# Kernel optimization log

Measured on AMD Instinct MI355X. Metric: run time of the kernel, lower is better.

The kernel has to match this reference:

```python
import math
import jax
import jax.numpy as jnp
from jax import lax

D_MODEL = 1024
BATCH = 8
SEQ = 8192
DEPTH = 2

GRID_W = 64
CTX_LEN = 256
GDN_HEADS = 8
GDN_DK = 128
GDN_DV = 128
GDN_QK = GDN_HEADS * GDN_DK
GDN_V = GDN_HEADS * GDN_DV
GDN_QKV = 2 * GDN_QK + GDN_V
SSM_INNER = 2 * D_MODEL
SSM_HEAD_DIM = 64
SSM_HEADS = SSM_INNER // SSM_HEAD_DIM
SSM_GROUPS = 8
SSM_HPG = SSM_HEADS // SSM_GROUPS
SSM_STATE = 128
SSM_GN = SSM_GROUPS * SSM_STATE
SSM_XBC = SSM_INNER + 2 * SSM_GN
CONV_K = 5
CHUNK = 64
D_FF = 4 * D_MODEL
DEEPNORM_ALPHA = (2 * DEPTH) ** 0.25
DEEPNORM_BETA = (8 * DEPTH) ** -0.25
LN_EPS = 1e-5
NORM_EPS = 1e-6
IN_SPLITS = (GDN_QKV, GDN_V, 2 * GDN_HEADS, 2 * GDN_HEADS, SSM_INNER, SSM_XBC, 2 * SSM_HEADS, D_MODEL, D_MODEL)
IN_DIM = sum(IN_SPLITS)


def split_cols(t):
    pts, acc = [], 0
    for s in IN_SPLITS[:-1]:
        acc += s
        pts.append(acc)
    return jnp.split(t, pts, axis=-1)


def layer_norm(t, g, b):
    tf = t.astype(jnp.float32)
    mu = jnp.mean(tf, -1, keepdims=True)
    var = jnp.mean(jnp.square(tf - mu), -1, keepdims=True)
    return ((tf - mu) * lax.rsqrt(var + LN_EPS)).astype(t.dtype) * g + b


def l2norm(t):
    return t * lax.rsqrt(jnp.sum(t * t, -1, keepdims=True) + NORM_EPS)


def dwconv(t, w):
    pad = w.shape[0] // 2
    L = t.shape[-2]
    tp = jnp.pad(t, [(0, 0)] * (t.ndim - 2) + [(pad, pad), (0, 0)])
    out = tp[..., 0:L, :] * w[0]
    for j in range(1, w.shape[0]):
        out = out + tp[..., j:j + L, :] * w[j]
    return out


def chunk_front(t, axis):
    n = t.shape[axis] // CHUNK
    t = t.reshape(t.shape[:axis] + (n, CHUNK) + t.shape[axis + 1:])
    return jnp.moveaxis(t, axis, 0)


def unchunk(t, axis):
    t = jnp.moveaxis(t, 0, axis)
    return t.reshape(t.shape[:axis] + (-1,) + t.shape[axis + 2:])


def mlp(h, w1, b1, w2, b2):
    return jnp.square(jax.nn.relu(h @ w1 + b1)) @ w2 + b2


def gdn_prep(qkv, a_raw, b_raw, A_log, dt_bias):
    Bsz, L, _ = qkv.shape
    qkv = qkv.astype(jnp.float32)

    def heads(t, d):
        return t.reshape(Bsz, L, GDN_HEADS, d).transpose(0, 2, 1, 3)

    q = l2norm(heads(qkv[..., :GDN_QK], GDN_DK)) * GDN_DK ** -0.5
    k = l2norm(heads(qkv[..., GDN_QK:2 * GDN_QK], GDN_DK))
    v = heads(qkv[..., 2 * GDN_QK:], GDN_DV)
    a = a_raw.astype(jnp.float32).reshape(Bsz, L, 2, GDN_HEADS)
    bt = b_raw.astype(jnp.float32).reshape(Bsz, L, 2, GDN_HEADS)
    g = (-jnp.exp(A_log.astype(jnp.float32)) * jax.nn.softplus(a + dt_bias.astype(jnp.float32))).transpose(2, 0, 3, 1)
    beta = jax.nn.sigmoid(bt).transpose(2, 0, 3, 1)
    return q, k, v, g, beta


def gdn_chunk_scan(q, k, v, g, beta, S0, with_out):
    strict = jnp.tril(jnp.ones((CHUNK, CHUNK), bool), -1)
    incl = jnp.tril(jnp.ones((CHUNK, CHUNK), bool))
    eye = jnp.eye(CHUNK, dtype=jnp.float32)
    xs = (chunk_front(q, 2), chunk_front(k, 2), chunk_front(v, 2), chunk_front(g, 2), chunk_front(beta, 2))

    def step(S, inp):
        qc, kc, vc, gc, bc = inp
        gcum = jnp.cumsum(gc, axis=-1)
        glast = gcum[..., -1:]
        diff = gcum[..., :, None] - gcum[..., None, :]
        kk = jnp.einsum('bhid,bhjd->bhij', kc, kc)
        a_mat = jnp.where(strict, bc[..., :, None] * kk * jnp.exp(jnp.where(strict, diff, 0.0)), 0.0)
        rhs = jnp.concatenate([(bc * jnp.exp(gcum))[..., None] * kc, bc[..., None] * vc], axis=-1)
        wu = lax.linalg.triangular_solve(eye + a_mat, rhs, left_side=True, lower=True, unit_diagonal=True)
        w_blk, u_blk = wu[..., :GDN_DK], wu[..., GDN_DK:]
        v_new = u_blk - jnp.einsum('bhck,bhkv->bhcv', w_blk, S)
        S_next = jnp.exp(glast)[..., None] * S + jnp.einsum('bhck,bhcv->bhkv', kc * jnp.exp(glast - gcum)[..., None], v_new)
        if not with_out:
            return S_next, None
        qk = jnp.where(incl, jnp.einsum('bhid,bhjd->bhij', qc, kc) * jnp.exp(jnp.where(incl, diff, 0.0)), 0.0)
        o = jnp.einsum('bhck,bhkv->bhcv', qc * jnp.exp(gcum)[..., None], S) + jnp.einsum('bhij,bhjv->bhiv', qk, v_new)
        return S_next, o

    S_final, o = lax.scan(step, S0, xs)
    return S_final, (unchunk(o, 2) if with_out else None)


def gdn_bidir(lat, ctx, with_ctx_out):
    q, k, v, g, beta = lat
    qc, kc, vc, gc, bc = ctx
    S0 = jnp.zeros((q.shape[0], GDN_HEADS, GDN_DK, GDN_DV), jnp.float32)
    f = lambda t: jnp.flip(t, axis=2)
    s_f, oc_f = gdn_chunk_scan(qc, kc, vc, gc[0], bc[0], S0, with_ctx_out)
    s_b, oc_b = gdn_chunk_scan(f(qc), f(kc), f(vc), f(gc[1]), f(bc[1]), S0, with_ctx_out)
    _, o_f = gdn_chunk_scan(q, k, v, g[0], beta[0], s_f, True)
    _, o_b = gdn_chunk_scan(f(q), f(k), f(v), f(g[1]), f(beta[1]), s_b, True)
    o = o_f + f(o_b)
    o_c = (oc_f + f(oc_b)) if with_ctx_out else None
    return o, o_c


def gdn_gated_norm(o, gate, w):
    o = jnp.swapaxes(o, 1, 2)
    o = o * lax.rsqrt(jnp.mean(o * o, -1, keepdims=True) + NORM_EPS)
    Bsz, L = o.shape[:2]
    return (o.astype(gate.dtype) * w * jax.nn.silu(gate.reshape(Bsz, L, GDN_HEADS, GDN_DV))).reshape(Bsz, L, GDN_V)


def ssm_prep(xbc, dt_raw, A_log, dt_bias):
    Bsz, L, _ = xbc.shape
    xbc = xbc.astype(jnp.float32)
    xs = xbc[..., :SSM_INNER].reshape(Bsz, L, SSM_GROUPS, SSM_HPG, SSM_HEAD_DIM)
    Bm = xbc[..., SSM_INNER:SSM_INNER + SSM_GN].reshape(Bsz, L, SSM_GROUPS, SSM_STATE)
    Cm = xbc[..., SSM_INNER + SSM_GN:].reshape(Bsz, L, SSM_GROUPS, SSM_STATE)
    dt = jax.nn.softplus(dt_raw.astype(jnp.float32).reshape(Bsz, L, 2, SSM_HEADS) + dt_bias.astype(jnp.float32))
    dt = jnp.moveaxis(dt, 2, 0).reshape(2, Bsz, L, SSM_GROUPS, SSM_HPG)
    a_neg = -jnp.exp(A_log.astype(jnp.float32)).reshape(2, SSM_GROUPS, SSM_HPG)
    return xs, dt, a_neg, Bm, Cm


def ssd_chunk_scan(x, dt, a_neg, Bm, Cm, S0, with_out):
    incl = jnp.tril(jnp.ones((CHUNK, CHUNK), bool))
    xs = (chunk_front(x * dt[..., None], 1), chunk_front(dt * a_neg, 1), chunk_front(Bm, 1), chunk_front(Cm, 1))

    def step(S, inp):
        xdt, la, bc, cc = inp
        gcum = jnp.cumsum(la, axis=1)
        glast = gcum[:, -1]
        S_next = jnp.exp(glast)[..., None, None] * S + jnp.einsum('bcgn,bcgh,bcghp->bghnp', bc, jnp.exp(glast[:, None] - gcum), xdt)
        if not with_out:
            return S_next, None
        gt = jnp.moveaxis(gcum, 1, -1)
        diff = gt[..., :, None] - gt[..., None, :]
        decay = jnp.where(incl, jnp.exp(jnp.where(incl, diff, 0.0)), 0.0)
        cb = jnp.einsum('bign,bjgn->bgij', cc, bc)
        y = jnp.einsum('bgij,bghij,bjghp->bighp', cb, decay, xdt) + jnp.einsum('bign,bigh,bghnp->bighp', cc, jnp.exp(gcum), S)
        return S_next, y

    S_final, y = lax.scan(step, S0, xs)
    return S_final, (unchunk(y, 1) if with_out else None)


def ssd_bidir(lat, ctx, a_neg, D_skip, with_ctx_out):
    x, dt, Bm, Cm = lat
    xc, dtc, Bc, Cc = ctx
    S0 = jnp.zeros((x.shape[0], SSM_GROUPS, SSM_HPG, SSM_STATE, SSM_HEAD_DIM), jnp.float32)
    f = lambda t: jnp.flip(t, axis=1)
    d = D_skip.astype(jnp.float32).reshape(SSM_GROUPS, SSM_HPG, 1)
    s_f, yc_f = ssd_chunk_scan(xc, dtc[0], a_neg[0], Bc, Cc, S0, with_ctx_out)
    s_b, yc_b = ssd_chunk_scan(f(xc), f(dtc[1]), a_neg[1], f(Bc), f(Cc), S0, with_ctx_out)
    _, y_f = ssd_chunk_scan(x, dt[0], a_neg[0], Bm, Cm, s_f, True)
    _, y_b = ssd_chunk_scan(f(x), f(dt[1]), a_neg[1], f(Bm), f(Cm), s_b, True)
    y = y_f + f(y_b) + d * x
    y_c = (yc_f + f(yc_b) + d * xc) if with_ctx_out else None
    return y, y_c


def ssm_gated_norm(y, z, w):
    t = y * jax.nn.silu(z.astype(jnp.float32))
    shp = t.shape
    t = t.reshape(shp[:-1] + (SSM_GROUPS, -1))
    t = t * lax.rsqrt(jnp.mean(t * t, -1, keepdims=True) + NORM_EPS)
    return t.reshape(shp).astype(z.dtype) * w


def raster_to_cols_grid(t, rows):
    Bsz, L, C = t.shape
    return t.reshape(Bsz, rows, GRID_W, C).transpose(0, 2, 1, 3)


def cols_to_raster(t, rows):
    Bsz, L, C = t.shape
    return t.reshape(Bsz, GRID_W, rows, C).transpose(0, 2, 1, 3).reshape(Bsz, L, C)


def mixer(h, hc, rows, w_in, gdn_conv_w, gdn_A_log, gdn_dt_bias, gdn_norm_w,
          ssm_conv_w, ssm_conv_b, ssm_A_log, ssm_dt_bias, ssm_D, ssm_norm_w,
          w_proj_gdn, w_proj_ssm, w_out, with_ctx_out):
    Bsz, L, _ = h.shape
    qkv, gout, a_raw, b_raw, z, xbc, dt_raw, gate_a, gate_b = split_cols(h @ w_in)
    qkv_c, gout_c, a_c, b_c, z_c, xbc_c, dt_c, gate_ac, gate_bc = split_cols(hc @ w_in)

    qkv = jax.nn.silu(dwconv(qkv.reshape(Bsz, rows, GRID_W, GDN_QKV), gdn_conv_w).reshape(Bsz, L, GDN_QKV))
    qkv_c = jax.nn.silu(dwconv(qkv_c, gdn_conv_w))
    o, o_c = gdn_bidir(gdn_prep(qkv, a_raw, b_raw, gdn_A_log, gdn_dt_bias),
                       gdn_prep(qkv_c, a_c, b_c, gdn_A_log, gdn_dt_bias), with_ctx_out)
    y_a = gdn_gated_norm(o, gout, gdn_norm_w)

    xbc = jax.nn.silu(dwconv(raster_to_cols_grid(xbc, rows), ssm_conv_w) + ssm_conv_b).reshape(Bsz, L, SSM_XBC)
    dt_cols = raster_to_cols_grid(dt_raw, rows).reshape(Bsz, L, 2 * SSM_HEADS)
# ... rest of the reference not shown
```

## Files before the change

kernel.hip:

```cpp
#include <hip/hip_runtime.h>
#include <hip/hip_cooperative_groups.h>
#include <cstdio>
namespace cg = cooperative_groups;

typedef unsigned short bf16_t;
typedef short bf16x8 __attribute__((ext_vector_type(8)));
typedef float f32x4 __attribute__((ext_vector_type(4)));
typedef float f32x2 __attribute__((ext_vector_type(2)));
typedef unsigned u32x4 __attribute__((ext_vector_type(4)));

constexpr int D = 1024, SEQ = 8192, LC = 256;
constexpr int G = 2, NGRP = 4;
constexpr int MLAT = G * SEQ, MCTX = G * LC, MG = MLAT + MCTX;
constexpr int IN_DIM = 12384, LDP = 12416;
constexpr int C_GOUT = 3072, C_A = 4096, C_B = 4112, C_Z = 4128, C_XBC = 6176, C_DT = 10272, C_GA = 10336, C_GB = 11360;
constexpr float DN_ALPHA = 1.4142135623730951f;

constexpr size_t SZ_WIN = (size_t)LDP * 1024 * 2;
constexpr size_t OFF_WIN = 0;
constexpr size_t OFF_WPG = OFF_WIN + SZ_WIN;
constexpr size_t OFF_WPS = OFF_WPG + 2097152;
constexpr size_t OFF_WOUT = OFF_WPS + 4194304;
constexpr size_t OFF_WFF1 = OFF_WOUT + 2097152;
constexpr size_t OFF_WFF2 = OFF_WFF1 + 8388608;
// ... 95 lines not shown
#pragma unroll
    for (int r = 0; r < 9; ++r) MODP[(((size_t)l * 16 + ks) * 9 + r) * 6144 + col] = acc[r];
  }
}
__device__ __forceinline__ void modfinal_phase(const Params& p) {
  const float* MODP = (const float*)(p.ws + OFF_MODP);
  float* MOD = (float*)(p.ws + OFF_MOD);
  for (int i = BIDX() * 256 + TIDX(); i < 2 * 9 * 6144; i += GDIM() * 256) {
    const int l = i / (9 * 6144), rem = i % (9 * 6144), col = rem % 6144;
    float s = p.b_mod[l * 6144 + col];
    for (int ks = 0; ks < 16; ++ks) s += MODP[((size_t)l * 16 + ks) * 9 * 6144 + rem];
    MOD[i] = s;
  }
}

__device__ __forceinline__ void modulate_phase(const Params& p, int l, int g) {
  const float* MOD = (const float*)(p.ws + OFF_MOD) + (size_t)l * 9 * 6144;
  bf16_t* H = (bf16_t*)(p.ws + OFF_H);
  for (int i = BIDX() * 256 + TIDX(); i < MG * 128; i += GDIM() * 256) {
    const int r = i >> 7, ch = (i & 127) * 8;
    const float* xr = xin_row(p, l, g, r) + ch;
    const float* m = MOD + (size_t)mod_row(g, r) * 6144;
    const float4 x0 = *(const float4*)xr, x1 = *(const float4*)(xr + 4);
    const float4 sh0 = *(const float4*)(m + ch), sh1 = *(const float4*)(m + ch + 4);
    const float4 sc0 = *(const float4*)(m + 1024 + ch), sc1 = *(const float4*)(m + 1024 + ch + 4);
    float f[8] = {x0.x * (1.f + sc0.x) + sh0.x, x0.y * (1.f + sc0.y) + sh0.y, x0.z * (1.f + sc0.z) + sh0.z, x0.w * (1.f + sc0.w) + sh0.w,
                  x1.x * (1.f + sc1.x) + sh1.x, x1.y * (1.f + sc1.y) + sh1.y, x1.z * (1.f + sc1.z) + sh1.z, x1.w * (1.f + sc1.w) + sh1.w};
    *(uint4*)(H + (size_t)r * D + ch) = pack8(f);
  }
}

struct Seg { const bf16_t* ap; const bf16_t* bp; int lda, ldb, nk; };

__device__ __forceinline__ bool tile_coord(int it, int nM, int nN, int& mt, int& nt) {
  const int nb = GDIM(), v = BIDX();
  long s;
  if ((nb & 7) == 0) { const int per = nb >> 3; s = (long)it * nb + (v & 7) * per + (v >> 3); } else s = (long)it * nb + v;
  if (s >= (long)nM * nN) return false;
  const int band = (int)(s / (8 * nN)), r = (int)(s - (long)band * 8 * nN);
  const int bsz = (nM - band * 8) < 8 ? (nM - band * 8) : 8;
  nt = r / bsz; mt = band * 8 + (r % bsz);
  return true;
}

#define ZERO_ACC(acc) { _Pragma("unroll") for (int i_ = 0; i_ < 4; ++i_) { _Pragma("unroll") for (int j_ = 0; j_ < 4; ++j_) acc[i_][j_] = (f32x4){0.f, 0.f, 0.f, 0.f}; } }
#define EPI_LOOP(...) { const int lane_ = TIDX() & 63, w_ = TIDX() >> 6; \
  _Pragma("unroll") for (int i_ = 0; i_ < 4; ++i_) { const int row = m0 + (w_ >> 1) * 64 + i_ * 16 + (lane_ & 15); \
  _Pragma("unroll") for (int j_ = 0; j_ < 4; ++j_) { const int col = n0 + (w_ & 1) * 64 + j_ * 16 + (lane_ >> 4) * 4; f32x4& v = acc[i_][j_]; __VA_ARGS__ } } }

template <class Prob>
__device__ __forceinline__ void gemm_stream(Prob& pr, bf16_t* sm) {
  const int tid = TIDX(), lane = tid & 63, w = tid >> 6, wr = w >> 1, wc = w & 1;
  const int lr = tid >> 3, lk = (tid & 7) * 8;
  const int fr = lane & 15, fq = lane >> 4;
  const int aoff = (wr * 64 + fr) * 72 + fq * 8, boff = 9216 + (wc * 64 + fr) * 72 + fq * 8;
  const int soff = lr * 72 + lk;
  Seg cur, nxt;
  if (!pr.seg(0, cur, lr, lk)) return;
  bool has_nxt = pr.seg(1, nxt, lr, lk);
  u32x4 r0a[4], r0b[4], r1a[4], r1b[4];
#pragma unroll
  for (int i = 0; i < 4; ++i) { r0a[i] = (u32x4){0u, 0u, 0u, 0u}; r0b[i] = r0a[i]; r1a[i] = r0a[i]; r1b[i] = r0a[i]; }
  f32x4 acc[4][4];
#define GS_LOAD(RA, RB, KT) { const int kt_ = (KT); const bf16_t* ap_ = nullptr; const bf16_t* bp_ = nullptr; int lda_ = 0, ldb_ = 0; bool ok_ = true; \
    if (kt_ < cur.nk) { ap_ = cur.ap + kt_ * 64; bp_ = cur.bp + kt_ * 64; lda_ = cur.lda; ldb_ = cur.ldb; } \
    else if (has_nxt) { ap_ = nxt.ap + (kt_ - cur.nk) * 64; bp_ = nxt.bp + (kt_ - cur.nk) * 64; lda_ = nxt.lda; ldb_ = nxt.ldb; } else ok_ = false; \
    if (ok_) { _Pragma("unroll") for (int i = 0; i < 4; ++i) { RA[i] = *(const u32x4*)(ap_ + (size_t)i * 32 * lda_); RB[i] = *(const u32x4*)(bp_ + (size_t)i * 32 * ldb_); } } }
#define GS_STORE(RA, RB, KT, STAGE) { if ((KT) < cur.nk || has_nxt) { bf16_t* st_ = (STAGE) + soff; \
    _Pragma("unroll") for (int i = 0; i < 4; ++i) { *(u32x4*)(st_ + i * 32 * 72) = RA[i]; *(u32x4*)(st_ + 9216 + i * 32 * 72) = RB[i]; } } }
#define GS_COMPUTE(STAGE) { const bf16_t* cs_ = (STAGE); _Pragma("unroll") for (int kk = 0; kk < 2; ++kk) { bf16x8 af[4], bfr[4]; \
    _Pragma("unroll") for (int i = 0; i < 4; ++i) { af[i] = *(const bf16x8*)(cs_ + aoff + i * 16 * 72 + kk * 32); bfr[i] = *(const bf16x8*)(cs_ + boff + i * 16 * 72 + kk * 32); } \
    _Pragma("unroll") for (int i = 0; i < 4; ++i) { _Pragma("unroll") for (int j = 0; j < 4; ++j) acc[i][j] = __builtin_amdgcn_mfma_f32_16x16x32_bf16(bfr[j], af[i], acc[i][j], 0, 0, 0); } } }
  GS_LOAD(r0a, r0b, 0)
  __syncthreads();
  GS_STORE(r0a, r0b, 0, sm)
  __syncthreads();
  GS_LOAD(r0a, r0b, 1)
  GS_LOAD(r1a, r1b, 2)
  for (int idx = 0;; ++idx) {
    pr.begin(idx, acc);
    for (int kt = 0; kt < cur.nk; kt += 2) {
      GS_COMPUTE(sm)
      GS_STORE(r0a, r0b, kt + 1, sm + 18432)
      GS_LOAD(r0a, r0b, kt + 3)
      __syncthreads();
      GS_COMPUTE(sm + 18432)
      GS_STORE(r1a, r1b, kt + 2, sm)
      GS_LOAD(r1a, r1b, kt + 4)
      __syncthreads();
    }
    pr.end(idx, acc);
    if (!has_nxt) break;
    cur = nxt; has_nxt = pr.seg(idx + 2, nxt, lr, lk);
  }
#undef GS_LOAD
#undef GS_STORE
#undef GS_COMPUTE
}

__device__ __forceinline__ void gemm_inproj_phase(const Params& p, bf16_t* sm) {
  struct Pr {
    const bf16_t* A; const bf16_t* W; bf16_t* P; int nM, nN;
    __device__ bool seg(int idx, Seg& s, int lr, int lk) const { int mt, nt; if (!tile_coord(idx, nM, nN, mt, nt)) return false;
      s.ap = A + (size_t)(mt * 128 + lr) * D + lk; s.bp = W + (size_t)(nt * 128 + lr) * D + lk; s.lda = D; s.ldb = D; s.nk = 16; return true; }
    __device__ void begin(int, f32x4 (&acc)[4][4]) const { ZERO_ACC(acc) }
    __device__ void end(int idx, f32x4 (&acc)[4][4]) const { int mt, nt; tile_coord(idx, nM, nN, mt, nt); const int m0 = mt * 128, n0 = nt * 128;
      EPI_LOOP({ uint2 o; o.x = pack2(v[0], v[1]); o.y = pack2(v[2], v[3]); *(uint2*)(P + (size_t)row * LDP + col) = o; }) }
  } pr{(const bf16_t*)(p.ws + OFF_H), (const bf16_t*)(p.ws + OFF_WIN), (bf16_t*)(p.ws + OFF_P), MG / 128, LDP / 128};
  gemm_stream(pr, sm);
}
__device__ __forceinline__ void gemm_proj_phase(const Params& p, int M, bf16_t* sm) {
  struct Pr {
    const bf16_t* YA; const bf16_t* YBn; const bf16_t* Wg; const bf16_t* Ws; const bf16_t* P; bf16_t* U; int nM, nN;
    __device__ bool seg(int idx, Seg& s, int lr, int lk) const { int mt, nt; if (!tile_coord(idx >> 1, nM, nN, mt, nt)) return false;
      if ((idx & 1) == 0) { s.ap = YA + (size_t)(mt * 128 + lr) * 1024 + lk; s.bp = Wg + (size_t)(nt * 128 + lr) * 1024 + lk; s.lda = 1024; s.ldb = 1024; s.nk = 16; }
      else { s.ap = YBn + (size_t)(mt * 128 + lr) * 2048 + lk; s.bp = Ws + (size_t)(nt * 128 + lr) * 2048 + lk; s.lda = 2048; s.ldb = 2048; s.nk = 32; }
      return true; }
    __device__ void begin(int idx, f32x4 (&acc)[4][4]) const { if ((idx & 1) == 0) ZERO_ACC(acc) }
    __device__ void end(int idx, f32x4 (&acc)[4][4]) const { int mt, nt; tile_coord(idx >> 1, nM, nN, mt, nt); const int m0 = mt * 128, n0 = nt * 128;
      if ((idx & 1) == 0) {
        EPI_LOOP({ const uint2 ga = *(const uint2*)(P + (size_t)row * LDP + C_GA + col); const uint2 gb = *(const uint2*)(P + (size_t)row * LDP + C_GB + col);
          v[0] *= (1.f + __expf(-lo16(gb.x))) / (1.f + __expf(-lo16(ga.x))); v[1] *= (1.f + __expf(-hi16(gb.x))) / (1.f + __expf(-hi16(ga.x)));
          v[2] *= (1.f + __expf(-lo16(gb.y))) / (1.f + __expf(-lo16(ga.y))); v[3] *= (1.f + __expf(-hi16(gb.y))) / (1.f + __expf(-hi16(ga.y))); })
      } else {
        EPI_LOOP({ const uint2 gb = *(const uint2*)(P + (size_t)row * LDP + C_GB + col);
          uint2 o; o.x = pack2(v[0] * sigmoidf_(lo16(gb.x)), v[1] * sigmoidf_(hi16(gb.x))); o.y = pack2(v[2] * sigmoidf_(lo16(gb.y)), v[3] * sigmoidf_(hi16(gb.y)));
          *(uint2*)(U + (size_t)row * D + col) = o; })
      } }
  } pr{(const bf16_t*)(p.ws + OFF_QKV), (const bf16_t*)(p.ws + OFF_QKV) + (size_t)MG * 1024, (const bf16_t*)(p.ws + OFF_WPG), (const bf16_t*)(p.ws + OFF_WPS),
       (const bf16_t*)(p.ws + OFF_P), (bf16_t*)(p.ws + OFF_H), M / 128, 8};
  gemm_stream(pr, sm);
}
__device__ __forceinline__ void gemm_wout_phase(const Params& p, int l, int g, int M, bf16_t* sm) {
  struct Pr {
    const Params& p; int l, g; const bf16_t* U; const bf16_t* W; const float* MOD; int nM, nN;
    __device__ bool seg(int idx, Seg& s, int lr, int lk) const { int mt, nt; if (!tile_coord(idx, nM, nN, mt, nt)) return false;
      s.ap = U + (size_t)(mt * 128 + lr) * D + lk; s.bp = W + (size_t)(nt * 128 + lr) * D + lk; s.lda = D; s.ldb = D; s.nk = 16; return true; }
    __device__ void begin(int, f32x4 (&acc)[4][4]) const { ZERO_ACC(acc) }
    __device__ void end(int idx, f32x4 (&acc)[4][4]) const { int mt, nt; tile_coord(idx, nM, nN, mt, nt); const int m0 = mt * 128, n0 = nt * 128;
      EPI_LOOP({ const float4 xr = *(const float4*)(xin_row(p, l, g, row) + col); const float4 g1 = *(const float4*)(MOD + (size_t)mod_row(g, row) * 6144 + 2048 + col);
        float4 o; o.x = DN_ALPHA * xr.x + g1.x * v[0]; o.y = DN_ALPHA * xr.y + g1.y * v[1]; o.z = DN_ALPHA * xr.z + g1.z * v[2]; o.w = DN_ALPHA * xr.w + g1.w * v[3];
// ... 282 lines not shown
  bf16_t* sT = sVbT + 32 * 40;
  bf16_t* sM = sT + 32 * 40;
  bf16_t* sXT = sM + 32 * 40;
  bf16_t* sVnT = sXT + 32 * 40;
  bf16_t* sST = sVnT + 32 * 40;
  float* sG = (float*)(sST + 32 * 136);
  const bf16_t* QKV = (const bf16_t*)(p.ws + OFF_QKV);
  const float* GBF = (const float*)(p.ws + OFF_GBF);
  const bf16_t* TMB = (const bf16_t*)(p.ws + OFF_TMB);
  bf16_t* OUT = (bf16_t*)(p.ws + (dir ? OFF_OB : OFF_OF));
  const int ltok = tid & 31, lp = tid >> 5;
  const size_t item0 = (size_t)((b_l * 8 + h) * 2 + dir) * 264;
  struct Stage { u32x4 k0, k1, q0, q1, v, tm; float g, be, gl; };
  Stage st0, st1;
  constexpr int NCH = (256 + 8192) / 32;
  auto gload = [&](Stage& st, int c) __attribute__((always_inline)) {
    const int s0 = (c < NCH ? c : NCH - 1) * 32;
    const size_t row = (size_t)gdn_rowof(b_l, dir, s0 + ltok);
    const bf16_t* src = QKV + row * 3072 + h * 128;
    st.k0 = *(const u32x4*)(src + 1024 + lp * 8); st.k1 = *(const u32x4*)(src + 1024 + (lp + 8) * 8);
    st.q0 = *(const u32x4*)(src + lp * 8); st.q1 = *(const u32x4*)(src + (lp + 8) * 8);
    st.v = *(const u32x4*)(src + 2048 + dvq * 32 + (lp & 3) * 8);
    st.tm = *(const u32x4*)(TMB + (item0 + (c < NCH ? c : NCH - 1)) * 2048 + (tid >> 7) * 1024 + ((tid & 127) >> 2) * 32 + (tid & 3) * 8);
    st.g = GBF[row * 32 + dir * 8 + h]; st.be = GBF[row * 32 + 16 + dir * 8 + h];
    st.gl = GBF[(size_t)gdn_rowof(b_l, dir, s0 + 31) * 32 + dir * 8 + h];
  };
  auto lstore = [&](const Stage& st) __attribute__((always_inline)) {
    const float skb = st.be * __expf(st.g), skd = __expf(st.gl - st.g);
    {
      float f[8]; uint4 o;
      f[0] = lo16(st.k0[0]); f[1] = hi16(st.k0[0]); f[2] = lo16(st.k0[1]); f[3] = hi16(st.k0[1]); f[4] = lo16(st.k0[2]); f[5] = hi16(st.k0[2]); f[6] = lo16(st.k0[3]); f[7] = hi16(st.k0[3]);
      bf16_t* t0 = sKdT + (lp * 8) * 40 + ltok;
#pragma unroll
      for (int e = 0; e < 8; ++e) t0[e * 40] = f2bf(f[e] * skd);
#pragma unroll
      for (int e = 0; e < 8; ++e) f[e] *= skb;
      o = pack8(f); *(uint4*)(sKb + ltok * 136 + lp * 8) = o;
      f[0] = lo16(st.k1[0]); f[1] = hi16(st.k1[0]); f[2] = lo16(st.k1[1]); f[3] = hi16(st.k1[1]); f[4] = lo16(st.k1[2]); f[5] = hi16(st.k1[2]); f[6] = lo16(st.k1[3]); f[7] = hi16(st.k1[3]);
      bf16_t* t1 = sKdT + ((lp + 8) * 8) * 40 + ltok;
#pragma unroll
      for (int e = 0; e < 8; ++e) t1[e * 40] = f2bf(f[e] * skd);
#pragma unroll
      for (int e = 0; e < 8; ++e) f[e] *= skb;
      o = pack8(f); *(uint4*)(sKb + ltok * 136 + (lp + 8) * 8) = o;
    }
    *(u32x4*)(sQ + ltok * 136 + lp * 8) = st.q0; *(u32x4*)(sQ + ltok * 136 + (lp + 8) * 8) = st.q1;
    if (tid < 128) {
      bf16_t* tv = sVbT + (lp * 8) * 40 + ltok;
#pragma unroll
      for (int e = 0; e < 4; ++e) { tv[(2 * e) * 40] = f2bf(lo16(st.v[e]) * st.be); tv[(2 * e + 1) * 40] = f2bf(hi16(st.v[e]) * st.be); }
      *(u32x4*)(sT + ((tid & 127) >> 2) * 40 + (tid & 3) * 8) = st.tm;
    } else {
      *(u32x4*)(sM + ((tid & 127) >> 2) * 40 + (tid & 3) * 8) = st.tm;
    }
    if (tid < 32) sG[tid] = st.g;
  };
  f32x4 S[4];
#pragma unroll
  for (int t = 0; t < 4; ++t) S[t] = (f32x4){0.f, 0.f, 0.f, 0.f};
  __syncthreads();
  for (int i = tid; i < 32 * 136 / 2; i += 256) ((unsigned*)sST)[i] = 0u;
  gload(st0, 0); lstore(st0);
  __syncthreads();
  gload(st0, 1); gload(st1, 2);
  auto body = [&](int c) __attribute__((always_inline)) {
    const int dv = ta * 16 + fr, i0 = tb * 16 + fq * 4;
    {
      f32x4 pr = (f32x4){0.f, 0.f, 0.f, 0.f};
#pragma unroll
      for (int ks = 0; ks < 4; ++ks) {
        const bf16x8 kb = *(const bf16x8*)(sKb + (tb * 16 + fr) * 136 + ks * 32 + fq * 8);
        const bf16x8 sf = *(const bf16x8*)(sST + (ta * 16 + fr) * 136 + ks * 32 + fq * 8);
        pr = __builtin_amdgcn_mfma_f32_16x16x32_bf16(kb, sf, pr, 0, 0, 0);
      }
      const uint2 vb = *(const uint2*)(sVbT + dv * 40 + i0);
      uint2 o; o.x = pack2(lo16(vb.x) - pr[0], hi16(vb.x) - pr[1]); o.y = pack2(lo16(vb.y) - pr[2], hi16(vb.y) - pr[3]);
      *(uint2*)(sXT + dv * 40 + i0) = o;
    }
    __syncthreads();
    {
      const bf16x8 tf = *(const bf16x8*)(sT + (tb * 16 + fr) * 40 + fq * 8);
      const bf16x8 xf = *(const bf16x8*)(sXT + (ta * 16 + fr) * 40 + fq * 8);
      const f32x4 vn = __builtin_amdgcn_mfma_f32_16x16x32_bf16(tf, xf, (f32x4){0.f, 0.f, 0.f, 0.f}, 0, 0, 0);
      uint2 o; o.x = pack2(vn[0], vn[1]); o.y = pack2(vn[2], vn[3]);
      *(uint2*)(sVnT + dv * 40 + i0) = o;
    }
    __syncthreads();
    const float eglast = __expf(sG[31]);
    {
      f32x4 oa = (f32x4){0.f, 0.f, 0.f, 0.f};
#pragma unroll
      for (int ks = 0; ks < 4; ++ks) {
        const bf16x8 qf = *(const bf16x8*)(sQ + (ta * 16 + fr) * 136 + ks * 32 + fq * 8);
        const bf16x8 sf = *(const bf16x8*)(sST + (tb * 16 + fr) * 136 + ks * 32 + fq * 8);
        oa = __builtin_amdgcn_mfma_f32_16x16x32_bf16(sf, qf, oa, 0, 0, 0);
      }
      const int i = ta * 16 + fr;
// ... 42 lines not shown
  bf16_t* sST = sM + 32 * 40;
  float* sG = (float*)(sST + 64 * 136);
  const bf16_t* XBC = (const bf16_t*)(p.ws + OFF_XBC);
  const float* DTF = (const float*)(p.ws + OFF_DTF);
  bf16_t* OUT = (bf16_t*)(p.ws + (dir ? OFF_YB : OFF_YF));
  const int ltok = tid & 31, lpart = tid >> 5;
  struct Stage { u32x4 b0, b1, c0, c1, x; float dt, g, gl; };
  Stage st0, st1;
  constexpr int NCH = (256 + 8192) / 32;
  auto gload = [&](Stage& st, int c) __attribute__((always_inline)) {
    const int s0 = (c < NCH ? c : NCH - 1) * 32;
    const size_t row = (size_t)ssd_rowof(b_l, dir, s0 + ltok);
    const bf16_t* xr = XBC + row * 4096;
    st.b0 = *(const u32x4*)(xr + 2048 + grp * 128 + lpart * 8);
    st.b1 = *(const u32x4*)(xr + 2048 + grp * 128 + (lpart + 8) * 8);
    st.c0 = *(const u32x4*)(xr + 3072 + grp * 128 + lpart * 8);
    st.c1 = *(const u32x4*)(xr + 3072 + grp * 128 + (lpart + 8) * 8);
    st.x = *(const u32x4*)(xr + head * 64 + lpart * 8);
    st.dt = DTF[row * 128 + dir * 32 + head];
    st.g = DTF[row * 128 + 64 + dir * 32 + head];
    st.gl = DTF[(size_t)ssd_rowof(b_l, dir, s0 + 31) * 128 + 64 + dir * 32 + head];
  };
  auto lstore = [&](const Stage& st) __attribute__((always_inline)) {
    *(u32x4*)(sB + ltok * 136 + lpart * 8) = st.b0;
    *(u32x4*)(sB + ltok * 136 + (lpart + 8) * 8) = st.b1;
    *(u32x4*)(sC + ltok * 136 + lpart * 8) = st.c0;
    *(u32x4*)(sC + ltok * 136 + (lpart + 8) * 8) = st.c1;
    const float wj = __expf(st.gl - st.g);
    bf16_t* t0 = sBT + (lpart * 8) * 40 + ltok;
    bf16_t* t1 = sBT + ((lpart + 8) * 8) * 40 + ltok;
    bf16_t* tx = sXT + (lpart * 8) * 40 + ltok;
#pragma unroll
    for (int e = 0; e < 4; ++e) {
      t0[(2 * e) * 40] = f2bf(lo16(st.b0[e]) * wj); t0[(2 * e + 1) * 40] = f2bf(hi16(st.b0[e]) * wj);
      t1[(2 * e) * 40] = f2bf(lo16(st.b1[e]) * wj); t1[(2 * e + 1) * 40] = f2bf(hi16(st.b1[e]) * wj);
      tx[(2 * e) * 40] = f2bf(lo16(st.x[e]) * st.dt); tx[(2 * e + 1) * 40] = f2bf(hi16(st.x[e]) * st.dt);
    }
    if (tid < 32) sG[tid] = st.g;
  };
  f32x4 S[8];
#pragma unroll
  for (int i = 0; i < 8; ++i) S[i] = (f32x4){0.f, 0.f, 0.f, 0.f};
  __syncthreads();
  for (int i = lane; i < 16 * 136 / 2; i += 64) ((unsigned*)(sST + w * 16 * 136))[i] = 0u;
  gload(st0, 0); lstore(st0);
  __syncthreads();
  gload(st0, 1); gload(st1, 2);
  auto body = [&](int c) __attribute__((always_inline)) {
    {
      const int ti = w >> 1, tj = w & 1;
      f32x4 cb = (f32x4){0.f, 0.f, 0.f, 0.f};
      if (tj <= ti) {
#pragma unroll
        for (int ks = 0; ks < 4; ++ks) {
          const bf16x8 af = *(const bf16x8*)(sC + (ti * 16 + fr) * 136 + ks * 32 + fq * 8);
          const bf16x8 bf = *(const bf16x8*)(sB + (tj * 16 + fr) * 136 + ks * 32 + fq * 8);
          cb = __builtin_amdgcn_mfma_f32_16x16x32_bf16(bf, af, cb, 0, 0, 0);
        }
      }
      const int i = ti * 16 + fr, j0 = tj * 16 + fq * 4;
      const float gi = sG[i];
      float m[4];
#pragma unroll
      for (int r = 0; r < 4; ++r) { const int j = j0 + r; const float gj = sG[j]; m[r] = (j <= i) ? cb[r] * __expf(gi - gj) : 0.f; }
      uint2 o; o.x = pack2(m[0], m[1]); o.y = pack2(m[2], m[3]);
      *(uint2*)(sM + i * 40 + j0) = o;
    }
    __syncthreads();
    const bf16x8 xfrag = *(const bf16x8*)(sXT + (w * 16 + fr) * 40 + fq * 8);
    const float eglast = __expf(sG[31]);
#pragma unroll
    for (int ti = 0; ti < 2; ++ti) {
      f32x4 y = (f32x4){0.f, 0.f, 0.f, 0.f};
#pragma unroll
      for (int ks = 0; ks < 4; ++ks) {
        const bf16x8 af = *(const bf16x8*)(sC + (ti * 16 + fr) * 136 + ks * 32 + fq * 8);
        const bf16x8 bf = *(const bf16x8*)(sST + (w * 16 + fr) * 136 + ks * 32 + fq * 8);
        y = __builtin_amdgcn_mfma_f32_16x16x32_bf16(bf, af, y, 0, 0, 0);
      }
      const int i = ti * 16 + fr;
      const float eg = __expf(sG[i]);
      y *= eg;
      const bf16x8 mf = *(const bf16x8*)(sM + i * 40 + fq * 8);
      y = __builtin_amdgcn_mfma_f32_16x16x32_bf16(xfrag, mf, y, 0, 0, 0);
      uint2 o; o.x = pack2(y[0], y[1]); o.y = pack2(y[2], y[3]);
      *(uint2*)(OUT + (size_t)ssd_rowof(b_l, dir, c * 32 + i) * 2048 + head * 64 + w * 16 + fq * 4) = o;
    }
#pragma unroll
    for (int tn = 0; tn < 8; ++tn) {
      const bf16x8 bf = *(const bf16x8*)(sBT + (tn * 16 + fr) * 40 + fq * 8);
      S[tn] *= eglast;
      S[tn] = __builtin_amdgcn_mfma_f32_16x16x32_bf16(bf, xfrag, S[tn], 0, 0, 0);
    }
#pragma unroll
    for (int tn = 0; tn < 8; ++tn) {
      uint2 o; o.x = pack2(S[tn][0], S[tn][1]); o.y = pack2(S[tn][2], S[tn][3]);
      *(uint2*)(sST + (w * 16 + fr) * 136 + tn * 16 + fq * 4) = o;
    }
    __syncthreads();
  };
  for (int c = 0; c < NCH; c += 2) {
    body(c);
    lstore(st0); gload(st0, c + 3);
    __syncthreads();
    body(c + 1);
    if (c + 2 < NCH) lstore(st1);
    gload(st1, c + 4);
    __syncthreads();
  }
}

__device__ __forceinline__ void scan_phase(const Params& p, unsigned char* sm) {
  for (int item = BIDX(); item < 256; item += GDIM()) {
    if (item < 128) gdn_chunk_item(p, item, sm); else ssd_chunk_item(p, item - 128, sm);
    __syncthreads();
  }
}

__device__ __forceinline__ void gnorm_phase(const Params& p, int l, int M) {
  const bf16_t* P = (const bf16_t*)(p.ws + OFF_P);
  const bf16_t* OF = (const bf16_t*)(p.ws + OFF_OF); const bf16_t* OB = (const bf16_t*)(p.ws + OFF_OB);
  const bf16_t* YF = (const bf16_t*)(p.ws + OFF_YF); const bf16_t* YB = (const bf16_t*)(p.ws + OFF_YB);
  const bf16_t* XBC = (const bf16_t*)(p.ws + OFF_XBC);
  bf16_t* YA = (bf16_t*)(p.ws + OFF_QKV); bf16_t* YBn = YA + (size_t)MG * 1024;
  const int gtid = BIDX() * 256 + TIDX(), gsz = GDIM() * 256;
  const float* nw = p.gdn_norm_w + l * 128;
  for (int idx = gtid; idx < M * 128; idx += gsz) {
    const int r = idx >> 7, c8 = (idx & 127) * 8;
    const uint4 a = *(const uint4*)(OF + (size_t)r * 1024 + c8), b = *(const uint4*)(OB + (size_t)r * 1024 + c8);
    const uint4 gt = *(const uint4*)(P + (size_t)r * LDP + C_GOUT + c8);
    float fa[8], fb[8], fg[8]; UNPACK8(a, fa); UNPACK8(b, fb); UNPACK8(gt, fg);
    float ss = 0.f;
#pragma unroll
    for (int e = 0; e < 8; ++e) { fa[e] += fb[e]; ss += fa[e] * fa[e]; }
    ss += __shfl_xor(ss, 1); ss += __shfl_xor(ss, 2); ss += __shfl_xor(ss, 4); ss += __shfl_xor(ss, 8);
    const float rs = rsqrtf(ss * (1.f / 128.f) + 1e-6f);
    const float4 w0 = *(const float4*)(nw + (c8 & 127)), w1 = *(const float4*)(nw + (c8 & 127) + 4);
    const float wv[8] = {w0.x, w0.y, w0.z, w0.w, w1.x, w1.y, w1.z, w1.w};
#pragma unroll
    for (int e = 0; e < 8; ++e) fa[e] = fa[e] * rs * wv[e] * siluf_(fg[e]);
    *(uint4*)(YA + (size_t)r * 1024 + c8) = pack8(fa);
  }
  const float* sw = p.ssm_norm_w + l * 2048; const float* Dk = p.ssm_D + l * 32;
  for (int idx = gtid; idx < M * 256; idx += gsz) {
    const int r = idx >> 8, c8 = (idx & 255) * 8;
    const uint4 a = *(const uint4*)(YF + (size_t)r * 2048 + c8), b = *(const uint4*)(YB + (size_t)r * 2048 + c8);
// ... 80 lines not shown
            asm volatile("s_waitcnt vmcnt(0)" ::: "memory");
        }
    }
    __syncthreads();
}

#ifndef STOP_AFTER
#define STOP_AFTER 0
#endif
#define SYNC() { xcd_barrier(xb); if (++nsync == STOP_AFTER) return; }
#define PH(CALL) { CALL; }
__global__ void __launch_bounds__(256, 2) mega(Params p) {
  cg::grid_group grid = cg::this_grid();
  int nsync = 0;
  __shared__ __attribute__((aligned(16))) unsigned char smem[SMEM_BYTES];
  __shared__ uint4 xb_words;
  if (threadIdx.x == 0) xb_words = make_uint4(0u, 0u, 0u, 0u);
  __syncthreads();
  XcdBarrier xb = xcd_barrier_post((unsigned*)(p.ws + OFF_BAR), (volatile LAS unsigned*)&xb_words);
  float* smf = (float*)smem; bf16_t* smh = (bf16_t*)smem;
  for (int l = 0; l < 2; ++l) {
    PH(transpose_phase(p.w_in + (size_t)l * 1024 * IN_DIM, (bf16_t*)(p.ws + OFF_WIN), 1024, IN_DIM, LDP, smf))
    PH(transpose_phase(p.w_proj_gdn + (size_t)l * 1024 * 1024, (bf16_t*)(p.ws + OFF_WPG), 1024, 1024, 1024, smf))
    PH(transpose_phase(p.w_proj_ssm + (size_t)l * 2048 * 1024, (bf16_t*)(p.ws + OFF_WPS), 2048, 1024, 1024, smf))
    PH(transpose_phase(p.w_out + (size_t)l * 1024 * 1024, (bf16_t*)(p.ws + OFF_WOUT), 1024, 1024, 1024, smf))
    PH(transpose_phase(p.w_ff1 + (size_t)l * 1024 * 4096, (bf16_t*)(p.ws + OFF_WFF1), 1024, 4096, 4096, smf))
    PH(transpose_phase(p.w_ff2 + (size_t)l * 4096 * 1024, (bf16_t*)(p.ws + OFF_WFF2), 4096, 1024, 1024, smf))
    if (l == 0) { PH(modpart_phase(p, smf)) grid.sync(); PH(modfinal_phase(p)) }
    SYNC();
    const bool last = (l == 1);
    const int Mpost = last ? MLAT : MG;
    for (int g = 0; g < NGRP; ++g) {
      PH(modulate_phase(p, l, g)) SYNC();
      PH(gemm_inproj_phase(p, smh)) SYNC();
      PH(conv_phase(p, l)) SYNC();
      PH(gdn_prep_phase(p, smem)) SYNC();
      PH(scan_phase(p, smem)) SYNC();
      PH(gnorm_phase(p, l, Mpost)) SYNC();
      PH(gemm_proj_phase(p, Mpost, smh)) SYNC();
      PH(gemm_wout_phase(p, l, g, Mpost, smh)) SYNC();
      PH(ln_phase(p, l, g, Mpost, p.ln1_g + l * D, p.ln1_b + l * D, true)) SYNC();
      PH(gemm_ff1_phase(p, l, Mpost, smh)) SYNC();
      PH(gemm_ff2_phase(p, l, g, Mpost, smh)) SYNC();
      PH(ln_phase(p, l, g, Mpost, p.ln2_g + l * D, p.ln2_b + l * D, false)) SYNC();
    }
  }
}

extern "C" void kernel_launch(void* const* d_in, const int* in_sizes, int n_in, void* d_out, int out_size, void* d_ws, size_t ws_size,
                              hipStream_t stream) {
  static int grid_blocks = 0;
  if (!grid_blocks) {
    int dev = 0, cus = 0, per_cu = 0;
    (void)hipGetDevice(&dev);
    (void)hipDeviceGetAttribute(&cus, hipDeviceAttributeMultiprocessorCount, dev);
    (void)hipOccupancyMaxActiveBlocksPerMultiprocessor(&per_cu, mega, 256, 0);
    if (per_cu > 2) per_cu = 2;
    grid_blocks = cus * per_cu;
    if (ws_size < WS_TOTAL) fprintf(stderr, "workspace too small: %zu < %zu\n", ws_size, WS_TOTAL);
  }
  Params p{};
  const float** pp = (const float**)&p;
  for (int i = 0; i < 28; ++i) pp[i] = (const float*)d_in[i];
  p.out = (float*)d_out;
  p.ws = (unsigned char*)d_ws;
  (void)hipMemsetAsync((unsigned char*)d_ws + OFF_BAR, 0, 16384, stream);
  void* args[] = {&p};
  hipError_t e = hipLaunchCooperativeKernel((void*)mega, dim3(grid_blocks), dim3(256), args, 0, stream);
  if (e != hipSuccess) fprintf(stderr, "cooperative launch failed: %s (grid %d)\n", hipGetErrorString(e), grid_blocks);
}
// ... 1 lines not shown
```

Baseline: 19.29 ms.

## Split in-projection GEMM and overlap its second part with the scan phase

The in-projection GEMM is split into two column-tile sets. The set needed by conv and scan runs first. The remaining tiles (gate/output columns used later) run concurrently with the chunked scan on spare blocks when the grid has at least 512 blocks, or serially after the scan otherwise. The change also removes branches in the GEMM load/store macros, adds scheduling barriers between prefetch loads, packs bf16 conversions in pairs for the transposed LDS writes, and vectorizes the gate reads in the SSD mask. It aims to fill idle blocks during the scan, which only has 256 work items. The cost is more complex scheduling, plus unconditional loads that read the current segment again when no next segment exists.

```diff
diff --git a/kernel.hip b/kernel.hip
--- a/kernel.hip
+++ b/kernel.hip
@@ -151,8 +151,7 @@
 
 struct Seg { const bf16_t* ap; const bf16_t* bp; int lda, ldb, nk; };
 
-__device__ __forceinline__ bool tile_coord(int it, int nM, int nN, int& mt, int& nt) {
-  const int nb = GDIM(), v = BIDX();
+__device__ __forceinline__ bool tile_coord_sub(int it, int nM, int nN, int nb, int v, int& mt, int& nt) {
   long s;
   if ((nb & 7) == 0) { const int per = nb >> 3; s = (long)it * nb + (v & 7) * per + (v >> 3); } else s = (long)it * nb + v;
   if (s >= (long)nM * nN) return false;
@@ -160,6 +159,11 @@
   const int bsz = (nM - band * 8) < 8 ? (nM - band * 8) : 8;
   nt = r / bsz; mt = band * 8 + (r % bsz);
   return true;
+}
+__device__ __forceinline__ bool tile_coord(int it, int nM, int nN, int& mt, int& nt) { return tile_coord_sub(it, nM, nN, GDIM(), BIDX(), mt, nt); }
+__device__ __forceinline__ int inproj_ntile(int part, int e) {
+  if (part == 0) return e < 24 ? e : (e == 24 ? 32 : 23 + e);
+  return e < 8 ? 24 + e : (e < 23 ? 25 + e : 58 + e);
 }
 
 #define ZERO_ACC(acc) { _Pragma("unroll") for (int i_ = 0; i_ < 4; ++i_) { _Pragma("unroll") for (int j_ = 0; j_ < 4; ++j_) acc[i_][j_] = (f32x4){0.f, 0.f, 0.f, 0.f}; } }
@@ -181,12 +185,13 @@
 #pragma unroll
   for (int i = 0; i < 4; ++i) { r0a[i] = (u32x4){0u, 0u, 0u, 0u}; r0b[i] = r0a[i]; r1a[i] = r0a[i]; r1b[i] = r0a[i]; }
   f32x4 acc[4][4];
-#define GS_LOAD(RA, RB, KT) { const int kt_ = (KT); const bf16_t* ap_ = nullptr; const bf16_t* bp_ = nullptr; int lda_ = 0, ldb_ = 0; bool ok_ = true; \
-    if (kt_ < cur.nk) { ap_ = cur.ap + kt_ * 64; bp_ = cur.bp + kt_ * 64; lda_ = cur.lda; ldb_ = cur.ldb; } \
-    else if (has_nxt) { ap_ = nxt.ap + (kt_ - cur.nk) * 64; bp_ = nxt.bp + (kt_ - cur.nk) * 64; lda_ = nxt.lda; ldb_ = nxt.ldb; } else ok_ = false; \
-    if (ok_) { _Pragma("unroll") for (int i = 0; i < 4; ++i) { RA[i] = *(const u32x4*)(ap_ + (size_t)i * 32 * lda_); RB[i] = *(const u32x4*)(bp_ + (size_t)i * 32 * ldb_); } } }
-#define GS_STORE(RA, RB, KT, STAGE) { if ((KT) < cur.nk || has_nxt) { bf16_t* st_ = (STAGE) + soff; \
-    _Pragma("unroll") for (int i = 0; i < 4; ++i) { *(u32x4*)(st_ + i * 32 * 72) = RA[i]; *(u32x4*)(st_ + 9216 + i * 32 * 72) = RB[i]; } } }
+#define GS_LOAD(RA, RB, KT) { const int kt_ = (KT); const bf16_t* ap_ = cur.ap; const bf16_t* bp_ = cur.bp; int lda_ = cur.lda, ldb_ = cur.ldb; \
+    if (kt_ < cur.nk) { ap_ += kt_ * 64; bp_ += kt_ * 64; } \
+    else if (has_nxt) { ap_ = nxt.ap + (kt_ - cur.nk) * 64; bp_ = nxt.bp + (kt_ - cur.nk) * 64; lda_ = nxt.lda; ldb_ = nxt.ldb; } \
+      \
+    _Pragma("unroll") for (int i = 0; i < 4; ++i) { RA[i] = *(const u32x4*)(ap_ + (size_t)i * 32 * lda_); RB[i] = *(const u32x4*)(bp_ + (size_t)i * 32 * ldb_); } }
+#define GS_STORE(RA, RB, KT, STAGE) { bf16_t* st_ = (STAGE) + soff; \
+    _Pragma("unroll") for (int i = 0; i < 4; ++i) { *(u32x4*)(st_ + i * 32 * 72) = RA[i]; *(u32x4*)(st_ + 9216 + i * 32 * 72) = RB[i]; } }
 #define GS_COMPUTE(STAGE) { const bf16_t* cs_ = (STAGE); _Pragma("unroll") for (int kk = 0; kk < 2; ++kk) { bf16x8 af[4], bfr[4]; \
     _Pragma("unroll") for (int i = 0; i < 4; ++i) { af[i] = *(const bf16x8*)(cs_ + aoff + i * 16 * 72 + kk * 32); bfr[i] = *(const bf16x8*)(cs_ + boff + i * 16 * 72 + kk * 32); } \
     _Pragma("unroll") for (int i = 0; i < 4; ++i) { _Pragma("unroll") for (int j = 0; j < 4; ++j) acc[i][j] = __builtin_amdgcn_mfma_f32_16x16x32_bf16(bfr[j], af[i], acc[i][j], 0, 0, 0); } } }
@@ -195,7 +200,9 @@
   GS_STORE(r0a, r0b, 0, sm)
   __syncthreads();
   GS_LOAD(r0a, r0b, 1)
+  __builtin_amdgcn_sched_barrier(0);
   GS_LOAD(r1a, r1b, 2)
+  __builtin_amdgcn_sched_barrier(0);
   for (int idx = 0;; ++idx) {
     pr.begin(idx, acc);
     for (int kt = 0; kt < cur.nk; kt += 2) {
@@ -217,15 +224,15 @@
 #undef GS_COMPUTE
 }
 
-__device__ __forceinline__ void gemm_inproj_phase(const Params& p, bf16_t* sm) {
+__device__ __forceinline__ void gemm_inproj_phase(const Params& p, bf16_t* sm, int part, int nb, int v) {
   struct Pr {
-    const bf16_t* A; const bf16_t* W; bf16_t* P; int nM, nN;
-    __device__ bool seg(int idx, Seg& s, int lr, int lk) const { int mt, nt; if (!tile_coord(idx, nM, nN, mt, nt)) return false;
+    const bf16_t* A; const bf16_t* W; bf16_t* P; int nM, nN, part, nb, v;
+    __device__ bool seg(int idx, Seg& s, int lr, int lk) const { int mt, e; if (!tile_coord_sub(idx, nM, nN, nb, v, mt, e)) return false; const int nt = inproj_ntile(part, e);
       s.ap = A + (size_t)(mt * 128 + lr) * D + lk; s.bp = W + (size_t)(nt * 128 + lr) * D + lk; s.lda = D; s.ldb = D; s.nk = 16; return true; }
     __device__ void begin(int, f32x4 (&acc)[4][4]) const { ZERO_ACC(acc) }
-    __device__ void end(int idx, f32x4 (&acc)[4][4]) const { int mt, nt; tile_coord(idx, nM, nN, mt, nt); const int m0 = mt * 128, n0 = nt * 128;
+    __device__ void end(int idx, f32x4 (&acc)[4][4]) const { int mt, e; tile_coord_sub(idx, nM, nN, nb, v, mt, e); const int m0 = mt * 128, n0 = inproj_ntile(part, e) * 128;
       EPI_LOOP({ uint2 o; o.x = pack2(v[0], v[1]); o.y = pack2(v[2], v[3]); *(uint2*)(P + (size_t)row * LDP + col) = o; }) }
-  } pr{(const bf16_t*)(p.ws + OFF_H), (const bf16_t*)(p.ws + OFF_WIN), (bf16_t*)(p.ws + OFF_P), MG / 128, LDP / 128};
+  } pr{(const bf16_t*)(p.ws + OFF_H), (const bf16_t*)(p.ws + OFF_WIN), (bf16_t*)(p.ws + OFF_P), MG / 128, part == 0 ? 58 : 39, part, nb, v};
   gemm_stream(pr, sm);
 }
 __device__ __forceinline__ void gemm_proj_phase(const Params& p, int M, bf16_t* sm) {
@@ -574,14 +581,14 @@
       f[0] = lo16(st.k0[0]); f[1] = hi16(st.k0[0]); f[2] = lo16(st.k0[1]); f[3] = hi16(st.k0[1]); f[4] = lo16(st.k0[2]); f[5] = hi16(st.k0[2]); f[6] = lo16(st.k0[3]); f[7] = hi16(st.k0[3]);
       bf16_t* t0 = sKdT + (lp * 8) * 40 + ltok;
 #pragma unroll
-      for (int e = 0; e < 8; ++e) t0[e * 40] = f2bf(f[e] * skd);
+      for (int e = 0; e < 4; ++e) { const unsigned pk = pack2(f[2 * e] * skd, f[2 * e + 1] * skd); t0[(2 * e) * 40] = (bf16_t)(pk & 0xffffu); t0[(2 * e + 1) * 40] = (bf16_t)(pk >> 16); }
 #pragma unroll
       for (int e = 0; e < 8; ++e) f[e] *= skb;
       o = pack8(f); *(uint4*)(sKb + ltok * 136 + lp * 8) = o;
       f[0] = lo16(st.k1[0]); f[1] = hi16(st.k1[0]); f[2] = lo16(st.k1[1]); f[3] = hi16(st.k1[1]); f[4] = lo16(st.k1[2]); f[5] = hi16(st.k1[2]); f[6] = lo16(st.k1[3]); f[7] = hi16(st.k1[3]);
       bf16_t* t1 = sKdT + ((lp + 8) * 8) * 40 + ltok;
 #pragma unroll
-      for (int e = 0; e < 8; ++e) t1[e * 40] = f2bf(f[e] * skd);
+      for (int e = 0; e < 4; ++e) { const unsigned pk = pack2(f[2 * e] * skd, f[2 * e + 1] * skd); t1[(2 * e) * 40] = (bf16_t)(pk & 0xffffu); t1[(2 * e + 1) * 40] = (bf16_t)(pk >> 16); }
 #pragma unroll
       for (int e = 0; e < 8; ++e) f[e] *= skb;
       o = pack8(f); *(uint4*)(sKb + ltok * 136 + (lp + 8) * 8) = o;
@@ -590,7 +597,7 @@
     if (tid < 128) {
       bf16_t* tv = sVbT + (lp * 8) * 40 + ltok;
 #pragma unroll
-      for (int e = 0; e < 4; ++e) { tv[(2 * e) * 40] = f2bf(lo16(st.v[e]) * st.be); tv[(2 * e + 1) * 40] = f2bf(hi16(st.v[e]) * st.be); }
+      for (int e = 0; e < 4; ++e) { const unsigned pk = pack2(lo16(st.v[e]) * st.be, hi16(st.v[e]) * st.be); tv[(2 * e) * 40] = (bf16_t)(pk & 0xffffu); tv[(2 * e + 1) * 40] = (bf16_t)(pk >> 16); }
       *(u32x4*)(sT + ((tid & 127) >> 2) * 40 + (tid & 3) * 8) = st.tm;
     } else {
       *(u32x4*)(sM + ((tid & 127) >> 2) * 40 + (tid & 3) * 8) = st.tm;
@@ -604,7 +611,10 @@
   for (int i = tid; i < 32 * 136 / 2; i += 256) ((unsigned*)sST)[i] = 0u;
   gload(st0, 0); lstore(st0);
   __syncthreads();
-  gload(st0, 1); gload(st1, 2);
+  gload(st0, 1);
+  __builtin_amdgcn_sched_barrier(0);
+  gload(st1, 2);
+  __builtin_amdgcn_sched_barrier(0);
   auto body = [&](int c) __attribute__((always_inline)) {
     const int dv = ta * 16 + fr, i0 = tb * 16 + fq * 4;
     {
@@ -713,9 +723,11 @@
     bf16_t* tx = sXT + (lpart * 8) * 40 + ltok;
 #pragma unroll
     for (int e = 0; e < 4; ++e) {
-      t0[(2 * e) * 40] = f2bf(lo16(st.b0[e]) * wj); t0[(2 * e + 1) * 40] = f2bf(hi16(st.b0[e]) * wj);
-      t1[(2 * e) * 40] = f2bf(lo16(st.b1[e]) * wj); t1[(2 * e + 1) * 40] = f2bf(hi16(st.b1[e]) * wj);
-      tx[(2 * e) * 40] = f2bf(lo16(st.x[e]) * st.dt); tx[(2 * e + 1) * 40] = f2bf(hi16(st.x[e]) * st.dt);
+      const unsigned pa = pack2(lo16(st.b0[e]) * wj, hi16(st.b0[e]) * wj), pb = pack2(lo16(st.b1[e]) * wj, hi16(st.b1[e]) * wj);
+      const unsigned px = pack2(lo16(st.x[e]) * st.dt, hi16(st.x[e]) * st.dt);
+      t0[(2 * e) * 40] = (bf16_t)(pa & 0xffffu); t0[(2 * e + 1) * 40] = (bf16_t)(pa >> 16);
+      t1[(2 * e) * 40] = (bf16_t)(pb & 0xffffu); t1[(2 * e + 1) * 40] = (bf16_t)(pb >> 16);
+      tx[(2 * e) * 40] = (bf16_t)(px & 0xffffu); tx[(2 * e + 1) * 40] = (bf16_t)(px >> 16);
     }
     if (tid < 32) sG[tid] = st.g;
   };
@@ -726,7 +738,10 @@
   for (int i = lane; i < 16 * 136 / 2; i += 64) ((unsigned*)(sST + w * 16 * 136))[i] = 0u;
   gload(st0, 0); lstore(st0);
   __syncthreads();
-  gload(st0, 1); gload(st1, 2);
+  gload(st0, 1);
+  __builtin_amdgcn_sched_barrier(0);
+  gload(st1, 2);
+  __builtin_amdgcn_sched_barrier(0);
   auto body = [&](int c) __attribute__((always_inline)) {
     {
       const int ti = w >> 1, tj = w & 1;
@@ -741,9 +756,10 @@
       }
       const int i = ti * 16 + fr, j0 = tj * 16 + fq * 4;
       const float gi = sG[i];
+      const f32x4 gj = *(const f32x4*)(sG + j0);
       float m[4];
 #pragma unroll
-      for (int r = 0; r < 4; ++r) { const int j = j0 + r; const float gj = sG[j]; m[r] = (j <= i) ? cb[r] * __expf(gi - gj) : 0.f; }
+      for (int r = 0; r < 4; ++r) { const float e = __expf(fminf(gi - gj[r], 0.f)); m[r] = (j0 + r <= i) ? cb[r] * e : 0.f; }
       uint2 o; o.x = pack2(m[0], m[1]); o.y = pack2(m[2], m[3]);
       *(uint2*)(sM + i * 40 + j0) = o;
     }
@@ -791,8 +807,8 @@
   }
 }
 
-__device__ __forceinline__ void scan_phase(const Params& p, unsigned char* sm) {
-  for (int item = BIDX(); item < 256; item += GDIM()) {
+__device__ __forceinline__ void scan_phase(const Params& p, unsigned char* sm, int nb, int v) {
+  for (int item = v; item < 256; item += nb) {
     if (item < 128) gdn_chunk_item(p, item, sm); else ssd_chunk_item(p, item - 128, sm);
     __syncthreads();
   }
@@ -939,10 +955,15 @@
     const int Mpost = last ? MLAT : MG;
     for (int g = 0; g < NGRP; ++g) {
       PH(modulate_phase(p, l, g)) SYNC();
-      PH(gemm_inproj_phase(p, smh)) SYNC();
+      PH(gemm_inproj_phase(p, smh, 0, GDIM(), BIDX())) SYNC();
       PH(conv_phase(p, l)) SYNC();
       PH(gdn_prep_phase(p, smem)) SYNC();
-      PH(scan_phase(p, smem)) SYNC();
+      {
+        const int nb_ = GDIM(), v_ = BIDX();
+        if (nb_ >= 512) { if (v_ < 256) { PH(scan_phase(p, smem, 256, v_)) } else { PH(gemm_inproj_phase(p, smh, 1, nb_ - 256, v_ - 256)) } }
+        else { PH(scan_phase(p, smem, nb_, v_)) PH(gemm_inproj_phase(p, smh, 1, nb_, v_)) }
+      }
+      SYNC();
       PH(gnorm_phase(p, l, Mpost)) SYNC();
       PH(gemm_proj_phase(p, Mpost, smh)) SYNC();
       PH(gemm_wout_phase(p, l, g, Mpost, smh)) SYNC();
```

After: 18.41 ms. 1.05x faster.
